# Kernel tuning notes

Measured on AMD Instinct MI355X. Metric: run time of the kernel, lower is better.

## Reference

```python
import math
import jax, jax.numpy as jnp
from jax import lax

D_MODEL = 1024
BATCH = 8
SEQ = 4096
DEPTH = 1

GRID_W = 64
CTX_LEN = 256
N_MLA_HEADS = 8
QK_NOPE_DIM = 64
QK_ROPE_DIM = 32
V_HEAD_DIM = 64
Q_LORA_RANK = 384
KV_LORA_RANK = 256
MLA_WIDTH = N_MLA_HEADS * V_HEAD_DIM
S5_WIDTH = D_MODEL - MLA_WIDTH
S5_GROUP = 16
S5_GROUPS = S5_WIDTH // S5_GROUP
S5_STATE = 64
DT_MIN = 1e-3
DT_MAX = 1e-1
KV_END = Q_LORA_RANK + KV_LORA_RANK
ROPE_END = KV_END + QK_ROPE_DIM
D_IN = ROPE_END + S5_WIDTH
D_FF = ((8 * D_MODEL + 3 * 256 - 1) // (3 * 256)) * 256
ROPE_THETA = 10000.0
Q_BLOCK = 128
NORM_EPS = 1e-6
DN_ALPHA = (2.0 * DEPTH) ** 0.25
DN_BETA = (8.0 * DEPTH) ** -0.25


def layer_norm(x, g=None, b=None):
    xf = x.astype(jnp.float32)
    mu = xf.mean(-1, keepdims=True)
    var = jnp.square(xf - mu).mean(-1, keepdims=True)
    y = (xf - mu) * lax.rsqrt(var + NORM_EPS)
    if g is not None:
        y = y * g.astype(jnp.float32) + b.astype(jnp.float32)
    return y.astype(x.dtype)


def rms_norm(x, g):
    xf = x.astype(jnp.float32)
    y = xf * lax.rsqrt(jnp.mean(xf * xf, -1, keepdims=True) + NORM_EPS)
    return (y * g.astype(jnp.float32)).astype(x.dtype)


def adaln(cond, w_ada, b_ada):
    return jnp.split(jax.nn.silu(cond) @ w_ada + b_ada, 6, axis=-1)


def modulate(x, shift, scale):
    return layer_norm(x) * (1 + scale) + shift


def axial_rope(rows):
    row = jnp.repeat(jnp.arange(rows), GRID_W).astype(jnp.float32)
    col = jnp.tile(jnp.arange(GRID_W), rows).astype(jnp.float32)
    n_freq = QK_ROPE_DIM // 4
    freqs = ROPE_THETA ** (-jnp.arange(n_freq, dtype=jnp.float32) / n_freq)
    ang = jnp.concatenate([row[:, None] * freqs, col[:, None] * freqs], axis=-1)
    return jnp.cos(ang), jnp.sin(ang)


def rope2d(x, cos, sin):
    xr = x.astype(jnp.float32).reshape(x.shape[:-1] + (QK_ROPE_DIM // 2, 2))
    x0, x1 = xr[..., 0], xr[..., 1]
    out = jnp.stack([x0 * cos - x1 * sin, x0 * sin + x1 * cos], axis=-1)
    return out.reshape(x.shape).astype(x.dtype)


def mla_queries(p, q_norm_g, w_uq):
    q_c = rms_norm(p[..., :Q_LORA_RANK], q_norm_g)
    q = jnp.einsum('blr,rhe->blhe', q_c, w_uq)
    return q[..., :QK_NOPE_DIM], q[..., QK_NOPE_DIM:]


def mla_keys(p, kv_norm_g, w_uk, w_uv):
    kv_c = rms_norm(p[..., Q_LORA_RANK:KV_END], kv_norm_g)
    k_rope = p[..., KV_END:ROPE_END]
    k_nope = jnp.einsum('blr,rhe->blhe', kv_c, w_uk)
    v = jnp.einsum('blr,rhe->blhe', kv_c, w_uv)
    return k_nope, k_rope, v


def block_attention(q_nope, q_rope, k_nope, k_rope, v):
    b, lq = q_nope.shape[:2]
    nb = lq // Q_BLOCK
    scale = (QK_NOPE_DIM + QK_ROPE_DIM) ** -0.5

    def blocks(t):
        return jnp.moveaxis(t.reshape((b, nb, Q_BLOCK) + t.shape[2:]), 1, 0)

    def one_block(qs):
        qn, qr = qs
        s = jnp.einsum('bqhe,bkhe->bhqk', qn, k_nope) + jnp.einsum('bqhe,bke->bhqk', qr, k_rope)
        p = jax.nn.softmax(s.astype(jnp.float32) * scale, axis=-1).astype(v.dtype)
        return jnp.einsum('bhqk,bkhe->bqhe', p, v)

    o = lax.map(one_block, (blocks(q_nope), blocks(q_rope)))
    return jnp.moveaxis(o, 0, 1).reshape(b, lq, MLA_WIDTH)


def s5_discretise(lam_re, lam_im, log_dt, b_re, b_im):
    lam_re, lam_im = lam_re.astype(jnp.float32), lam_im.astype(jnp.float32)
    b_re, b_im = b_re.astype(jnp.float32), b_im.astype(jnp.float32)
    dt = jnp.exp(log_dt.astype(jnp.float32))[:, None]
    mag = jnp.exp(lam_re * dt)
    a_re, a_im = mag * jnp.cos(lam_im * dt), mag * jnp.sin(lam_im * dt)
    den = lam_re * lam_re + lam_im * lam_im
    f_re = ((a_re - 1) * lam_re + a_im * lam_im) / den
    f_im = (a_im * lam_re - (a_re - 1) * lam_im) / den
    bb_re = f_re[..., None] * b_re - f_im[..., None] * b_im
    bb_im = f_re[..., None] * b_im + f_im[..., None] * b_re
    return a_re, a_im, bb_re, bb_im


def complex_affine_combine(e1, e2):
    a1r, a1i, b1r, b1i = e1
    a2r, a2i, b2r, b2i = e2
    return (a2r * a1r - a2i * a1i,
            a2r * a1i + a2i * a1r,
            a2r * b1r - a2i * b1i + b2r,
            a2r * b1i + a2i * b1r + b2i)


def s5_states(u, a_re, a_im, bb_re, bb_im, reverse, h0=None):
    if reverse:
        u = jnp.flip(u, 0)
    bu_re = jnp.einsum('lbgc,gpc->lbgp', u, bb_re)
    bu_im = jnp.einsum('lbgc,gpc->lbgp', u, bb_im)
    if h0 is not None:
        bu_re = bu_re.at[0].add(a_re * h0[0] - a_im * h0[1])
        bu_im = bu_im.at[0].add(a_re * h0[1] + a_im * h0[0])
    n = u.shape[0]
    a_seq_re = jnp.broadcast_to(a_re, (n, 1) + a_re.shape)
    a_seq_im = jnp.broadcast_to(a_im, (n, 1) + a_im.shape)
    _, _, h_re, h_im = lax.associative_scan(complex_affine_combine, (a_seq_re, a_seq_im, bu_re, bu_im), axis=0)
    if reverse:
        h_re, h_im = jnp.flip(h_re, 0), jnp.flip(h_im, 0)
    return h_re, h_im


def s5_readout(h, c_re, c_im):
    h_re, h_im = h
    return (jnp.einsum('lbgp,gcp->lbgc', h_re, c_re.astype(jnp.float32))
            - jnp.einsum('lbgp,gcp->lbgc', h_im, c_im.astype(jnp.float32)))


def s5_glu(y, w_glu, b_glu):
    l, b = y.shape[:2]
    y = jnp.swapaxes(y.reshape(l, b, S5_WIDTH), 0, 1)
    z = jax.nn.gelu(y)
    return z * jax.nn.sigmoid(z @ w_glu.astype(jnp.float32) + b_glu.astype(jnp.float32))


def to_groups(u):
    return jnp.swapaxes(u, 0, 1).reshape(u.shape[1], u.shape[0], S5_GROUPS, S5_GROUP).astype(jnp.float32)


def s5_mixer(u_lat, u_ctx, lp, with_ctx_out):
    ul, uc = to_groups(u_lat), to_groups(u_ctx)
    d = lp['s5_d'].astype(jnp.float32).reshape(S5_GROUPS, S5_GROUP)
    y_lat = ul * d
    y_ctx = uc * d if with_ctx_out else None
    for direction, reverse in ((0, False), (1, True)):
        a_re, a_im, bb_re, bb_im = s5_discretise(lp['s5_lambda_re'][direction], lp['s5_lambda_im'][direction],
                                                 lp['s5_log_dt'][direction], lp['s5_b_re'][direction],
                                                 lp['s5_b_im'][direction])
        h_ctx = s5_states(uc, a_re, a_im, bb_re, bb_im, reverse)
        edge = 0 if reverse else -1
        h_lat = s5_states(ul, a_re, a_im, bb_re, bb_im, reverse, h0=(h_ctx[0][edge], h_ctx[1][edge]))
        y_lat = y_lat + s5_readout(h_lat, lp['s5_c_re'][direction], lp['s5_c_im'][direction])
        if with_ctx_out:
            y_ctx = y_ctx + s5_readout(h_ctx, lp['s5_c_re'][direction], lp['s5_c_im'][direction])
    out_lat = s5_glu(y_lat, lp['s5_w_glu'], lp['s5_b_glu']).astype(u_lat.dtype)
    out_ctx = s5_glu(y_ctx, lp['s5_w_glu'], lp['s5_b_glu']).astype(u_ctx.dtype) if with_ctx_out else None
    return out_lat, out_ctx


def mixer_sublayer(u_lat, u_ctx, lp, cos, sin, with_ctx_out):
    p_lat = u_lat @ lp['w_in']
    p_ctx = u_ctx @ lp['w_in']
    qn, qr = mla_queries(p_lat, lp['q_norm_g'], lp['w_uq'])
    qr = rope2d(qr, cos[:, None, :], sin[:, None, :])
    kn, kr, v = mla_keys(p_lat, lp['kv_norm_g'], lp['w_uk'], lp['w_uv'])
    kr = rope2d(kr, cos, sin)
    kn_c, kr_c, v_c = mla_keys(p_ctx, lp['kv_norm_g'], lp['w_uk'], lp['w_uv'])
    att_lat = block_attention(qn, qr, jnp.concatenate([kn_c, kn], 1), jnp.concatenate([kr_c, kr], 1),
                              jnp.concatenate([v_c, v], 1))
    s5_lat, s5_ctx = s5_mixer(p_lat[..., ROPE_END:], p_ctx[..., ROPE_END:], lp, with_ctx_out)
    y_lat = jnp.concatenate([att_lat, s5_lat], axis=-1) @ lp['w_out']
    y_ctx = None
    if with_ctx_out:
        qn_c, qr_c = mla_queries(p_ctx, lp['q_norm_g'], lp['w_uq'])
        att_ctx = block_attention(qn_c, qr_c, kn_c, kr_c, v_c)
        y_ctx = jnp.concatenate([att_ctx, s5_ctx], axis=-1) @ lp['w_out']
    return y_lat, y_ctx


def swiglu(u, w_gate_up, w_down):
    gate, up = jnp.split(u @ w_gate_up, 2, axis=-1)
    return (jax.nn.silu(gate) * up) @ w_down


def trunk_layer(x, ctx, mod_lat, mod_ctx, lp, cos, sin, with_ctx_out):
    sh1, sc1, g1, sh2, sc2, g2 = mod_lat
    csh1, csc1, cg1, csh2, csc2, cg2 = mod_ctx
    y_lat, y_ctx = mixer_sublayer(modulate(x, sh1, sc1), modulate(ctx, csh1, csc1), lp, cos, sin, with_ctx_out)
    x = layer_norm(DN_ALPHA * x + g1 * y_lat, lp['ln1_g'], lp['ln1_b'])
    x = layer_norm(DN_ALPHA * x + g2 * swiglu(modulate(x, sh2, sc2), lp['w_gate_up'], lp['w_down']),
                   lp['ln2_g'], lp['ln2_b'])
    if with_ctx_out:
        ctx = layer_norm(DN_ALPHA * ctx + cg1 * y_ctx, lp['ln1_g'], lp['ln1_b'])
        ctx = layer_norm(DN_ALPHA * ctx + cg2 * swiglu(modulate(ctx, csh2, csc2), lp['w_gate_up'], lp['w_down']),
                         lp['ln2_g'], lp['ln2_b'])
    return x, ctx


def setup_inputs(seed: int = 0) -> dict:
    key = jax.random.key(seed)
    ks = iter(jax.random.split(key, 29))
    f32 = jnp.float32

    def nrm(shape, scale):
        return jax.random.normal(next(ks), shape, f32) * scale

    lam_re = -0.5 + nrm((DEPTH, 2, S5_GROUPS, S5_STATE), 0.01)
    lam_im = jnp.pi * jnp.arange(S5_STATE, dtype=f32) + nrm((DEPTH, 2, S5_GROUPS, S5_STATE), 0.01)
    return {
        'x': nrm((BATCH, SEQ, D_MODEL), 1.0),
        'c': nrm((BATCH, D_MODEL), 1.0),
        'ctx': nrm((BATCH, CTX_LEN, D_MODEL), 1.0),
        'c_ctx': nrm((D_MODEL,), 1.0),
        'w_ada': nrm((DEPTH, D_MODEL, 6 * D_MODEL), D_MODEL ** -0.5),
        'b_ada': nrm((DEPTH, 6 * D_MODEL), 0.02),
        'w_in': nrm((DEPTH, D_MODEL, D_IN), D_MODEL ** -0.5),
        'q_norm_g': 1.0 + nrm((DEPTH, Q_LORA_RANK), 0.02),
        'kv_norm_g': 1.0 + nrm((DEPTH, KV_LORA_RANK), 0.02),
        'w_uq': nrm((DEPTH, Q_LORA_RANK, N_MLA_HEADS, QK_NOPE_DIM + QK_ROPE_DIM), Q_LORA_RANK ** -0.5),
        'w_uk': nrm((DEPTH, KV_LORA_RANK, N_MLA_HEADS, QK_NOPE_DIM), KV_LORA_RANK ** -0.5),
        'w_uv': nrm((DEPTH, KV_LORA_RANK, N_MLA_HEADS, V_HEAD_DIM), KV_LORA_RANK ** -0.5 * DN_BETA),
        's5_lambda_re': lam_re,
        's5_lambda_im': lam_im,
# ... rest of the reference not shown
```

## Files before the change

### kernel.hip

```cpp
#include <hip/hip_runtime.h>
#include <hip/hip_cooperative_groups.h>
#include <hip/hip_bf16.h>
#include <cstdio>
#include <cstdint>
#include <cmath>
namespace cg = cooperative_groups;

namespace pg8 {
#define PG8_LAS __attribute__((address_space(3)))
typedef unsigned short bf16_t;
typedef short bf16x8 __attribute__((ext_vector_type(8)));
typedef float f32x4 __attribute__((ext_vector_type(4)));
typedef float f32x2 __attribute__((ext_vector_type(2)));
typedef unsigned u32x4 __attribute__((ext_vector_type(4)));
constexpr int BM = 256, BK = 64, HALF = 128, HTB = HALF * BK * 2, STAGE_BYTES = 8 * HTB, NXCD = 8, WGM = 8;

__host__ __device__ __forceinline__ int lds_byte(int r, int c) { const int st = (r >> 4) * 2 + (c >> 5), rr = r & 15, cc = c & 31, ob = rr * 64 + cc * 2; return st * 1024 + (ob ^ (((ob >> 9) & 1) << 5)); }
__host__ __device__ __forceinline__ void stage_rc(int b, int& R, int& C) { const int st = b / 1024, sb = b % 1024, swz = sb ^ (((sb >> 9) & 1) << 5); R = (st >> 1) * 16 + swz / 64; C = (st & 1) * 32 + (swz % 64) / 2; }
__host__ __device__ __forceinline__ int perm32(int rho) { const int n = rho >> 4, i = rho & 15; return 8 * (i >> 2) + 4 * n + (i & 3); }

struct Unit { int pm, pn; };
struct Gemm { const bf16_t* A; const bf16_t* Bt; int K, lda, ldb; };

struct StaticOrder {
// ... 351 lines not shown
using bf16x8 = __attribute__((ext_vector_type(8))) short;
using s16x4 = __attribute__((ext_vector_type(4))) short;
using f32x16 = __attribute__((ext_vector_type(16))) float;
constexpr int NW = 8, QBLK = 32, KVBLK = 64;
constexpr float SCALE = 0.10206207261596577f;
constexpr float THR = 8.f;
constexpr int SHM_V = KVBLK * 64 * 2, SHM_K = KVBLK * 256;
#define KSWZ(row, colB) ((row) * 256 + ((colB) ^ (((row) & 7) << 4)))
#define SBAR() __builtin_amdgcn_sched_barrier(0)
__device__ __forceinline__ int crow(int r, int hi) { return (r & 3) + 8 * (r >> 2) + 4 * hi; }
__device__ __forceinline__ unsigned cvtpk(float lo, float hi) { unsigned r; asm volatile("v_cvt_pk_bf16_f32 %0, %1, %2" : "=v"(r) : "v"(lo), "v"(hi)); return r; }

__device__ __forceinline__ void partialSM(f32x16& p0, f32x16& p1, float& m_reg, float& mn, float& alpha) {
  constexpr float C = SCALE * 1.4426950408889634f;
  float pmax = p0[0];
#pragma unroll
  for (int r = 1; r < 16; ++r) pmax = fmaxf(pmax, p0[r]);
#pragma unroll
  for (int r = 0; r < 16; ++r) pmax = fmaxf(pmax, p1[r]);
  { auto rr = __builtin_amdgcn_permlane32_swap(__float_as_uint(pmax), __float_as_uint(pmax), false, false);
    pmax = fmaxf(__uint_as_float(rr[0]), __uint_as_float(rr[1])); }
  if (__builtin_expect(__all(pmax - m_reg <= THR / SCALE), 1)) { mn = m_reg; alpha = 1.f; }
  else { mn = fmaxf(m_reg, pmax); alpha = __builtin_amdgcn_exp2f((m_reg - mn) * C); m_reg = mn; }
  float mnC = -mn * C;
#pragma unroll
  for (int r = 0; r < 16; ++r) p0[r] = fmaf(p0[r], C, mnC);
#pragma unroll
  for (int r = 0; r < 16; ++r) p1[r] = fmaf(p1[r], C, mnC);
#pragma unroll
  for (int r = 0; r < 16; ++r) p0[r] = __builtin_amdgcn_exp2f(p0[r]);
}
__device__ __forceinline__ void finishSM(f32x16& p0, f32x16& p1, float alpha, float& l_reg, bf16x8& pa0, bf16x8& pa1, bf16x8& pa2, bf16x8& pa3) {
#pragma unroll
  for (int r = 0; r < 16; ++r) p1[r] = __builtin_amdgcn_exp2f(p1[r]);
  float ps = 0;
#pragma unroll
  for (int r = 0; r < 16; ++r) ps += p0[r];
#pragma unroll
  for (int r = 0; r < 16; ++r) ps += p1[r];
  { auto rr = __builtin_amdgcn_permlane32_swap(__float_as_uint(ps), __float_as_uint(ps), false, false);
    ps = __uint_as_float(rr[0]) + __uint_as_float(rr[1]); }
  l_reg = l_reg * alpha + ps;
#define PK4(P, BASE, OUT) do { unsigned a0 = cvtpk(P[BASE + 0], P[BASE + 1]), a1 = cvtpk(P[BASE + 2], P[BASE + 3]);   \
    unsigned b0 = cvtpk(P[BASE + 4], P[BASE + 5]), b1 = cvtpk(P[BASE + 6], P[BASE + 7]);                              \
    auto r0 = __builtin_amdgcn_permlane32_swap(a0, b0, false, false); auto r1 = __builtin_amdgcn_permlane32_swap(a1, b1, false, false); \
    u32x4 w = {r0[0], r1[0], r0[1], r1[1]}; OUT = *reinterpret_cast<bf16x8*>(&w); } while (0)
  PK4(p0, 0, pa0); PK4(p0, 8, pa1); PK4(p1, 0, pa2); PK4(p1, 8, pa3);
#undef PK4
}
__device__ __forceinline__ void qkt(f32x16& p0, f32x16& p1, const char* Ks, const bf16x8* qr, int r32, int hi) {
  p0 = f32x16{}; p1 = f32x16{};
#pragma unroll
  for (int d0 = 0; d0 < 6; ++d0) { const int cb = (d0 * 16 + hi * 8) * 2;
    bf16x8 b0 = *reinterpret_cast<const bf16x8*>(Ks + KSWZ(r32, cb));
    bf16x8 b1 = *reinterpret_cast<const bf16x8*>(Ks + KSWZ(32 + r32, cb));
    p0 = __builtin_amdgcn_mfma_f32_32x32x16_bf16(b0, qr[d0], p0, 0, 0, 0);
    p1 = __builtin_amdgcn_mfma_f32_32x32x16_bf16(b1, qr[d0], p1, 0, 0, 0); }
}
__device__ __forceinline__ int v_st(int k, int c) { const int kk = (k & ~0xC) | ((k & 4) << 1) | ((k & 8) >> 1); return ((kk >> 3) * 2 + (c >> 5)) * 512 + ((kk & 7) * 32 + (c & 31)) * 2; }
__device__ __forceinline__ int v_rd_base(int lane) { return ((lane & 3) << 3) | (((lane >> 2) & 3) << 6) | (((lane >> 4) & 1) << 5) | (((lane >> 5) & 1) << 8); }
constexpr int v_rd_off(int d0, int ks, int half) { return d0 * 512 + ks * 2048 + half * 1024; }
template <int OFF> __device__ __forceinline__ s16x4 tr_read(int vb) {
  s16x4 r; asm volatile("ds_read_b64_tr_b16 %0, %1 offset:%2" : "=&v"(r) : "v"(vb), "i"(OFF) : "memory"); return r;
}
template <int D0> __device__ __forceinline__ void pv_one(f32x16& od, int vb, bf16x8 pa0, bf16x8 pa1, bf16x8 pa2, bf16x8 pa3) {
  const s16x4 l0 = tr_read<v_rd_off(D0, 0, 0)>(vb), h0 = tr_read<v_rd_off(D0, 0, 1)>(vb), l1 = tr_read<v_rd_off(D0, 1, 0)>(vb), h1 = tr_read<v_rd_off(D0, 1, 1)>(vb);
  const s16x4 l2 = tr_read<v_rd_off(D0, 2, 0)>(vb), h2 = tr_read<v_rd_off(D0, 2, 1)>(vb), l3 = tr_read<v_rd_off(D0, 3, 0)>(vb), h3 = tr_read<v_rd_off(D0, 3, 1)>(vb);
  asm volatile("s_waitcnt lgkmcnt(0)" ::: "memory"); SBAR();
#define PK(L, H) (bf16x8){L[0], L[1], L[2], L[3], H[0], H[1], H[2], H[3]}
  od = __builtin_amdgcn_mfma_f32_32x32x16_bf16(pa0, PK(l0, h0), od, 0, 0, 0);
  od = __builtin_amdgcn_mfma_f32_32x32x16_bf16(pa1, PK(l1, h1), od, 0, 0, 0);
  od = __builtin_amdgcn_mfma_f32_32x32x16_bf16(pa2, PK(l2, h2), od, 0, 0, 0);
  od = __builtin_amdgcn_mfma_f32_32x32x16_bf16(pa3, PK(l3, h3), od, 0, 0, 0);
#undef PK
}
__device__ __forceinline__ void pv_d0(f32x16* o, int vb, bf16x8 pa0, bf16x8 pa1, bf16x8 pa2, bf16x8 pa3) {
  pv_one<0>(o[0], vb, pa0, pa1, pa2, pa3); pv_one<1>(o[1], vb, pa0, pa1, pa2, pa3);
}

__device__ __forceinline__ void attn_unit(const bf16_t* __restrict__ Qb, const bf16_t* __restrict__ Kh, const bf16_t* __restrict__ Vh, bf16_t* __restrict__ Ob, char* lds) {
  int tid_ = threadIdx.x; asm volatile("" : "+v"(tid_));
  const int tid = tid_, wid = tid >> 6, lane = tid & 63, r32 = lane & 31, hi = lane >> 5;
  char* V_lds = lds; char* K_lds = lds + 2 * SHM_V;
  float* ws = (float*)(lds + 2 * SHM_V + 2 * SHM_K) + wid * 64; float* li_l = ws; float* al_l = ws + 32;
  float m_reg = -1e30f, l_reg = 0; f32x16 o[2] = {}; bf16x8 qr[6];
  const bf16_t* Qw = Qb + (size_t)(wid * QBLK + r32) * 96 + hi * 8;
#pragma unroll
  for (int d0 = 0; d0 < 6; ++d0) qr[d0] = *reinterpret_cast<const bf16x8*>(Qw + d0 * 16);
  const int kc0 = tid, kc1 = 512 + (tid & 255);
  const int kst0 = KSWZ(kc0 / 12, (kc0 % 12) * 16), kst1 = KSWZ(kc1 / 12, (kc1 % 12) * 16);
  const int vst0 = v_st(tid >> 3, (tid & 7) * 8);
  const int vb0 = (int)(uintptr_t)V_lds + v_rd_base(lane);
  const char* Kg = (const char*)Kh; const char* Vg = (const char*)Vh;
  struct { bf16x8 k0, k1, v0; } sr_[2];
#define SLOAD(i, t) do { const char* kb_ = Kg + (size_t)(t) * 12288; const char* vb_ = Vg + (size_t)(t) * 8192; \
    sr_[i].k0 = *reinterpret_cast<const bf16x8*>(kb_ + kc0 * 16); sr_[i].k1 = *reinterpret_cast<const bf16x8*>(kb_ + kc1 * 16); sr_[i].v0 = *reinterpret_cast<const bf16x8*>(vb_ + tid * 16); } while (0)
#define SWRITE(b, i) do { *(bf16x8*)(V_lds + (b) * SHM_V + vst0) = sr_[i].v0; *(bf16x8*)(K_lds + (b) * SHM_K + kst0) = sr_[i].k0; \
    if (wid < 4) *(bf16x8*)(K_lds + (b) * SHM_K + kst1) = sr_[i].k1; } while (0)
#define SWAIT() asm volatile("s_waitcnt vmcnt(3)" ::: "memory")
#define RESC(a) do { if (__any((a) < 1.f)) { if (hi == 0) al_l[r32] = (a); asm volatile("s_waitcnt lgkmcnt(0)" ::: "memory"); \
    _Pragma("unroll") for (int d = 0; d < 2; ++d) _Pragma("unroll") for (int r = 0; r < 16; ++r) o[d][r] *= al_l[crow(r, hi)]; } } while (0)
  f32x16 pA0, pA1, pB0, pB1; float mnA, mnB, alA, alB; bf16x8 pa0, pa1, pa2, pa3; constexpr int NT = LK / KVBLK;
  SLOAD(0, 0); asm volatile("s_waitcnt vmcnt(0)" ::: "memory"); SWRITE(0, 0); __syncthreads();
  qkt(pA0, pA1, K_lds, qr, r32, hi); partialSM(pA0, pA1, m_reg, mnA, alA);
  SLOAD(1, 1); SLOAD(0, 2);
  SWAIT(); SWRITE(1, 1); __syncthreads();
  for (int j = 1; j + 1 < NT; j += 2) {
    SBAR(); qkt(pB0, pB1, K_lds + SHM_K, qr, r32, hi);
    finishSM(pA0, pA1, alA, l_reg, pa0, pa1, pa2, pa3); SBAR();
    SLOAD(1, j + 2); SBAR();
    pv_d0(o, vb0, pa0, pa1, pa2, pa3); partialSM(pB0, pB1, m_reg, mnB, alB);
    __syncthreads(); SWAIT(); SWRITE(0, 0);
    RESC(alB); __syncthreads();
    SBAR(); qkt(pA0, pA1, K_lds, qr, r32, hi);
    finishSM(pB0, pB1, alB, l_reg, pa0, pa1, pa2, pa3); SBAR();
    if (j + 3 < NT) SLOAD(0, j + 3); SBAR();
    pv_d0(o, vb0 + SHM_V, pa0, pa1, pa2, pa3); partialSM(pA0, pA1, m_reg, mnA, alA);
    __syncthreads(); SWAIT(); SWRITE(1, 1);
    RESC(alA); __syncthreads();
  }
  SBAR(); qkt(pB0, pB1, K_lds + SHM_K, qr, r32, hi);
  finishSM(pA0, pA1, alA, l_reg, pa0, pa1, pa2, pa3); SBAR();
  pv_d0(o, vb0, pa0, pa1, pa2, pa3); partialSM(pB0, pB1, m_reg, mnB, alB);
  __syncthreads(); RESC(alB);
  finishSM(pB0, pB1, alB, l_reg, pa0, pa1, pa2, pa3); SBAR();
  pv_d0(o, vb0 + SHM_V, pa0, pa1, pa2, pa3);
  if (hi == 0) li_l[r32] = l_reg; asm volatile("s_waitcnt lgkmcnt(0)" ::: "memory");
  float rli[16];
#pragma unroll
  for (int r = 0; r < 16; ++r) rli[r] = __builtin_amdgcn_rcpf(li_l[crow(r, hi)]);
  bf16_t* Ow = Ob + (size_t)(wid * QBLK) * DM;
#pragma unroll
  for (int r = 0; r < 16; ++r) { const int orow = crow(r, hi);
#pragma unroll
    for (int d0 = 0; d0 < 2; ++d0) { const unsigned w = cvtpk(o[d0][r] * rli[r], 0.f); Ow[(size_t)orow * DM + d0 * 32 + r32] = (bf16_t)(w & 0xffffu); } }
  __syncthreads();
#undef SLOAD
#undef SWRITE
#undef SWAIT
#undef RESC
}
#undef SBAR
}

#define LAS __attribute__((address_space(3)))
__device__ __forceinline__ float wave_sum(float v) {
#pragma unroll
    for (int o = 1; o < 64; o <<= 1) v += __shfl_xor(v, o);
    return v;
}
__device__ __forceinline__ unsigned pk2(float lo, float hi) { return pg8::cvt_pk_bf16(lo, hi); }

__device__ __forceinline__ void transpose_item(const float* W, int N, bf16_t* WT, int ldt, int k0, int n0, int drow0, const float* kscale, float* scr, int lane) {
#pragma unroll 8
    for (int i = 0; i < 32; ++i) { const int kk = 2 * i + (lane >> 5); float v = W[(size_t)(k0 + kk) * N + n0 + (lane & 31)]; if (kscale) v *= kscale[k0 + kk]; scr[kk * 33 + (lane & 31)] = v; }
    asm volatile("s_waitcnt lgkmcnt(0)" ::: "memory");
    const int c = lane & 7;
#pragma unroll
    for (int j = 0; j < 4; ++j) { const int n = (lane >> 3) + 8 * j; const float* s = scr + (8 * c) * 33 + n;
        u32x4 o; o.x = pk2(s[0 * 33], s[1 * 33]); o.y = pk2(s[2 * 33], s[3 * 33]); o.z = pk2(s[4 * 33], s[5 * 33]); o.w = pk2(s[6 * 33], s[7 * 33]);
        *(u32x4*)(WT + (size_t)(drow0 + n) * ldt + k0 + 8 * c) = o; }
    asm volatile("s_waitcnt lgkmcnt(0)" ::: "memory");
}

__device__ __forceinline__ void row_stats(const f32x4 (&v)[4], float& mean, float& rstd) {
    float s = 0.f;
#pragma unroll
    for (int j = 0; j < 4; ++j) s += (v[j][0] + v[j][1]) + (v[j][2] + v[j][3]);
    mean = wave_sum(s) * (1.f / DM); float s2 = 0.f;
#pragma unroll
    for (int j = 0; j < 4; ++j) { const f32x4 d = v[j] - mean; s2 += (d[0] * d[0] + d[1] * d[1]) + (d[2] * d[2] + d[3] * d[3]); }
    rstd = 1.f / sqrtf(wave_sum(s2) * (1.f / DM) + EPS);
}

#ifndef PHASES
#define PHASES 0xFFF
#endif
constexpr int NWAVES = 8, NTHREADS = 512, LDS_BYTES = 147456;

__global__ void __launch_bounds__(NTHREADS, 2) hymba_fwd(Params P) {
    extern __shared__ __attribute__((aligned(16))) unsigned char lds[];
    cg::grid_group grid = cg::this_grid();
    const int G = gridDim.x, bx = blockIdx.x;
    const int vcu = (G % 8 == 0) ? (bx % 8) * (G / 8) + bx / 8 : bx;
    const int NGW = G * NWAVES; const long NGT = (long)G * NTHREADS;
#define PHASE_IDS int tid_ = threadIdx.x; asm volatile("" : "+v"(tid_)); const int tid = tid_, lane = tid & 63, wave = __builtin_amdgcn_readfirstlane(tid >> 6); \
    const int gw = vcu * NWAVES + wave; const long gt = (long)bx * NTHREADS + tid; (void)lane; (void)gw; (void)gt;
    unsigned char* ws = P.ws;
    const float* x = P.in[0]; const float* cnd = P.in[1]; const float* ctx = P.in[2]; const float* cctx = P.in[3];
    const float* w_ada = P.in[4]; const float* b_ada = P.in[5];
    float* mods = (float*)(ws + WS_MODS); f32x2v* rope = (f32x2v*)(ws + WS_ROPE); f32x2v* AP = (f32x2v*)(ws + WS_AP); f32x2v* BBAR = (f32x2v*)(ws + WS_BBAR);
    float* KT = (float*)(ws + WS_KT); float* SS = (float*)(ws + WS_SS);
    bf16_t* WIN = (bf16_t*)(ws + WS_WIN); bf16_t* WUQ = (bf16_t*)(ws + WS_WUQ); bf16_t* WKV = (bf16_t*)(ws + WS_WKV); bf16_t* WGLU = (bf16_t*)(ws + WS_WGLU);
    bf16_t* WOUT = (bf16_t*)(ws + WS_WOUT); bf16_t* WGU = (bf16_t*)(ws + WS_WGU); bf16_t* WDN = (bf16_t*)(ws + WS_WDN);
    bf16_t* FM = (bf16_t*)(ws + WS_FM); bf16_t* ME = (bf16_t*)(ws + WS_ME); bf16_t* XN = (bf16_t*)(ws + WS_XN);
    bf16_t* HB = (bf16_t*)(ws + WS_H); bf16_t* PQ = (bf16_t*)(ws + WS_PQ); bf16_t* PKV = (bf16_t*)(ws + WS_PKV); bf16_t* A2 = (bf16_t*)(ws + WS_A2);
    float* LB = (float*)(ws + WS_LB); bf16_t* Qb = (bf16_t*)(ws + WS_Q); bf16_t* Kb = (bf16_t*)(ws + WS_K); bf16_t* Vb = (bf16_t*)(ws + WS_V);
    bf16_t* Zb = (bf16_t*)(ws + WS_Z); bf16_t* CAT = (bf16_t*)(ws + WS_CAT);
    PG8_LAS unsigned char* ldsl = (PG8_LAS unsigned char*)lds;

    if (PHASES & (1 << 0)) {
    PHASE_IDS
    if (bx < 192) {
        float* sc = (float*)lds;
        float* red = (float*)lds + 9 * 1024;
        for (int i = tid; i < 9 * 1024; i += NTHREADS) { const int r = i >> 10, k = i & 1023; const float v = r < 8 ? cnd[r * 1024 + k] : cctx[k]; sc[i] = v / (1.f + __expf(-v)); }
        __syncthreads();
        const int j = tid & 31, kk = tid >> 5, col = bx * 32 + j;
        float a[9];
#pragma unroll
        for (int r = 0; r < 9; ++r) a[r] = 0.f;
        for (int k = kk; k < 1024; k += 16) { const float w = w_ada[(size_t)k * 6144 + col];
#pragma unroll
            for (int r = 0; r < 9; ++r) a[r] += sc[r * 1024 + k] * w; }
#pragma unroll
        for (int r = 0; r < 9; ++r) red[(kk * 9 + r) * 32 + j] = a[r];
        __syncthreads();
        if (tid < 288) { const int r = tid >> 5, jj = tid & 31; float s = 0.f;
#pragma unroll
            for (int q = 0; q < 16; ++q) s += red[(q * 9 + r) * 32 + jj];
            mods[r * 6144 + bx * 32 + jj] = s + b_ada[bx * 32 + jj]; }
        __syncthreads();
    }
    {
        float* scr = (float*)(lds + wave * 16384);
        constexpr int NITEMS = 592 + 144 + 64 + 64 + 128 + 512 + 2816 + 1408;
        for (int it = gw; it < NITEMS; it += NGW) {
            int r = it;
            if (r < 592) { const int kb = r / 37, nb = r % 37; transpose_item(P.in[6], DIN, WIN, 1024, 64 * kb, 32 * nb, 32 * nb, nullptr, scr, lane); continue; } r -= 592;
            if (r < 144) { const int kb = r / 24, nb = r % 24; transpose_item(P.in[9], 768, WUQ, QLR, 64 * kb, 32 * nb, 32 * nb, P.in[7], scr, lane); continue; } r -= 144;
            if (r < 64) { const int kb = r / 16, nb = r % 16; transpose_item(P.in[10], 512, WKV, KVLR, 64 * kb, 32 * nb, 32 * nb, P.in[8], scr, lane); continue; } r -= 64;
            if (r < 64) { const int kb = r / 16, nb = r % 16; transpose_item(P.in[11], 512, WKV, KVLR, 64 * kb, 32 * nb, 512 + 32 * nb, P.in[8], scr, lane); continue; } r -= 64;
            if (r < 128) { const int kb = r / 16, nb = r % 16; transpose_item(P.in[20], 512, WGLU, 512, 64 * kb, 32 * nb, 32 * nb, nullptr, scr, lane); continue; } r -= 128;
            if (r < 512) { const int kb = r / 32, nb = r % 32; transpose_item(P.in[22], 1024, WOUT, 1024, 64 * kb, 32 * nb, 32 * nb, nullptr, scr, lane); continue; } r -= 512;
            if (r < 2816) { const int kb = r / 176, nb = r % 176, n0 = 32 * nb; const int n1 = n0 < DFF ? n0 : n0 - DFF; const int dr = (n1 >> 7) * 256 + (n1 & 127) + (n0 < DFF ? 0 : 128);
                transpose_item(P.in[25], 2 * DFF, WGU, 1024, 64 * kb, n0, dr, nullptr, scr, lane); continue; } r -= 2816;
            { const int kb = r / 32, nb = r % 32; transpose_item(P.in[26], 1024, WDN, DFF, 64 * kb, 32 * nb, 32 * nb, nullptr, scr, lane); }
        }
    }
    for (long i = gt; i < 96 * 1024 / 8; i += NGT) *(u32x4*)(WIN + (size_t)DIN * 1024 + i * 8) = (u32x4){0u, 0u, 0u, 0u};
    for (long i = gt; i < SEQ * 16; i += NGT) {
        const int l = (int)(i >> 4), pi = (int)(i & 15), f = pi & 7; const double pos = pi < 8 ? (double)(l >> 6) : (double)(l & 63);
        const double ang = pos * pow(10000.0, -(double)f / 8.0);
        rope[i] = (f32x2v){(float)cos(ang), (float)sin(ang)};
    }
    for (long i = gt; i < S5G * 2 * S5P * 33; i += NGT) {
        const int d = (int)(i % 33); const int r = (int)(i / 33), p = r & 63, dir = (r >> 6) & 1, g = r >> 7;
        const int li = (dir * S5G + g) * S5P + p;
        const double dt = exp((double)P.in[14][dir * S5G + g]), lr = (double)P.in[12][li], lim = (double)P.in[13][li];
        const double mag = exp(lr * dt * d), ang = lim * dt * d;
        AP[i] = (f32x2v){(float)(mag * cos(ang)), (float)(mag * sin(ang))};
    }
    for (long i = gt; i < S5G * 2 * S5P; i += NGT) {
        const int p = (int)(i & 63), dir = (int)((i >> 6) & 1), g = (int)(i >> 7);
        const int li = (dir * S5G + g) * S5P + p;
        const double dt = exp((double)P.in[14][dir * S5G + g]), lr = (double)P.in[12][li], lim = (double)P.in[13][li];
        const double mag = exp(lr * dt), are = mag * cos(lim * dt), aim = mag * sin(lim * dt), den = lr * lr + lim * lim;
        const double fre = ((are - 1.0) * lr + aim * lim) / den, fim = (aim * lr - (are - 1.0) * lim) / den;
#pragma unroll 4
        for (int c = 0; c < 16; ++c) { const double br = (double)P.in[15][(size_t)li * 16 + c], bi = (double)P.in[16][(size_t)li * 16 + c];
            BBAR[i * 16 + c] = (f32x2v){(float)(fre * br - fim * bi), (float)(fre * bi + fim * br)}; }
    }
    }
    grid.sync();

    if (PHASES & (1 << 1)) {
    PHASE_IDS
    for (int row = gw; row < MALL; row += NGW) {
        const bool latr = row < MLAT; const float* src = latr ? x + (size_t)row * DM : ctx + (size_t)(row - MLAT) * DM; const int r = latr ? (row >> 12) : 8;
        const f32x4* xr = (const f32x4*)src + lane; f32x4 v[4];
#pragma unroll
        for (int j = 0; j < 4; ++j) v[j] = xr[64 * j];
        float mean, rstd; row_stats(v, mean, rstd);
        const f32x4* sh = (const f32x4*)(mods + r * 6144) + lane; const f32x4* scl = (const f32x4*)(mods + r * 6144 + 1024) + lane;
        unsigned long long* o8 = (unsigned long long*)(XN + (size_t)row * DM) + lane;
#pragma unroll
        for (int j = 0; j < 4; ++j) { const f32x4 s_ = sh[64 * j], c_ = scl[64 * j]; const f32x4 y = (v[j] - mean) * rstd * (c_ + 1.0f) + s_;
            o8[64 * j] = (unsigned long long)pk2(y[0], y[1]) | ((unsigned long long)pk2(y[2], y[3]) << 32); }
    }
    for (long i = gt; i < (long)S5G * 256 * 64; i += NGT) {
        const int c8 = (int)(i & 1), j = (int)((i >> 1) & 31), r = (int)((i >> 6) & 255), g = (int)(i >> 14);
        const int ri = r & 1, p = (r >> 1) & 63, dir = r >> 7;
        const int ab = ((g * 2 + dir) * S5P + p);
        const f32x2v a = AP[ab * 33 + (dir == 0 ? 31 - j : j)];
        float o[8];
#pragma unroll
        for (int c = 0; c < 8; ++c) { const f32x2v bb = BBAR[(size_t)ab * 16 + c8 * 8 + c]; o[c] = ri == 0 ? a.x * bb.x - a.y * bb.y : a.x * bb.y + a.y * bb.x; }
        u32x4 w; w.x = pk2(o[0], o[1]); w.y = pk2(o[2], o[3]); w.z = pk2(o[4], o[5]); w.w = pk2(o[6], o[7]);
        *(u32x4*)(FM + ((size_t)g * 256 + r) * 512 + j * 16 + c8 * 8) = w;
    }
    for (long i = gt; i < (long)S5G * 512 * 32; i += NGT) {
        const int q = (int)(i & 31), rr = (int)((i >> 5) & 511), g = (int)(i >> 14);
        const int dir = q >> 4, p0 = (q & 15) * 4, ti = rr >> 4, co = rr & 15;
        float o[8];
#pragma unroll
        for (int k = 0; k < 4; ++k) { const int p = p0 + k; const size_t ci = ((size_t)(dir * S5G + g) * 16 + co) * S5P + p;
            const float cr = P.in[17][ci], cim = P.in[18][ci];
            const f32x2v a = AP[((g * 2 + dir) * S5P + p) * 33 + (dir == 0 ? ti + 1 : 32 - ti)];
            o[2 * k] = cr * a.x - cim * a.y; o[2 * k + 1] = -(cr * a.y + cim * a.x); }
        u32x4 w; w.x = pk2(o[0], o[1]); w.y = pk2(o[2], o[3]); w.z = pk2(o[4], o[5]); w.w = pk2(o[6], o[7]);
        *(u32x4*)(ME + ((size_t)g * 512 + rr) * 768 + 512 + dir * 128 + p0 * 2) = w;
    }
    for (long i = gt; i < (long)S5G * 2 * 32 * 256; i += NGT) {
        const int ci = (int)(i & 15), co = (int)((i >> 4) & 15), d = (int)((i >> 8) & 31), dir = (int)((i >> 13) & 1), g = (int)(i >> 14);
        float s = 0.f;
        for (int p = 0; p < S5P; ++p) { const size_t cidx = ((size_t)(dir * S5G + g) * 16 + co) * S5P + p; const float cr = P.in[17][cidx], cim = P.in[18][cidx];
            const int ab = (g * 2 + dir) * S5P + p; const f32x2v a = AP[ab * 33 + d], bb = BBAR[(size_t)ab * 16 + ci];
            const float gr = cr * a.x - cim * a.y, gi = cr * a.y + cim * a.x; s += gr * bb.x - gi * bb.y; }
        KT[i] = s;
    }
    }
    grid.sync();

    if (PHASES & (1 << 2)) {
    PHASE_IDS
    for (long i = gt; i < (long)S5G * 512 * 64; i += NGT) {
        const int c8 = (int)(i & 1), j = (int)((i >> 1) & 31), rr = (int)((i >> 6) & 511), g = (int)(i >> 15);
        const int ti = rr >> 4, co = rr & 15;
        float o[8];
#pragma unroll
        for (int k = 0; k < 8; ++k) o[k] = 0.f;
        if (j <= ti) { const float* kp = KT + ((((size_t)g * 2 + 0) * 32 + (ti - j)) * 16 + co) * 16 + c8 * 8;
#pragma unroll
            for (int k = 0; k < 8; ++k) o[k] += kp[k]; }
        if (j >= ti) { const float* kp = KT + ((((size_t)g * 2 + 1) * 32 + (j - ti)) * 16 + co) * 16 + c8 * 8;
#pragma unroll
            for (int k = 0; k < 8; ++k) o[k] += kp[k]; }
        if (j == ti && (co >> 3) == c8) { const float dv = P.in[19][g * 16 + co];
#pragma unroll
            for (int k = 0; k < 8; ++k) if (k == (co & 7)) o[k] += dv; }
        u32x4 w; w.x = pk2(o[0], o[1]); w.y = pk2(o[2], o[3]); w.z = pk2(o[4], o[5]); w.w = pk2(o[6], o[7]);
        *(u32x4*)(ME + ((size_t)g * 512 + rr) * 768 + j * 16 + c8 * 8) = w;
    }
    __syncthreads();
    {
        pg8::Gemm g{XN, WIN, 1024, 1024, 1024}; pg8::StaticOrder S; S.init(MALL, 1280, G, bx);
        EpiIn E{PQ, PKV, SS, Kb, A2, rope};
        pg8::gemm_phase<EpiIn, pg8::StaticOrder, true>(ldsl, g, S, E);
    }
    }
    grid.sync();

    if (PHASES & (1 << 3)) {
    PHASE_IDS
#ifndef DSEL
#define DSEL 7
#endif
    if (DSEL & 1) {
        pg8::Gemm g{A2, FM, 512, 768, 512}; SchedS1 S{G, (bx + G - 96) % G};
        EpiS1 E{LB};
        pg8::gemm_phase<EpiS1, SchedS1, true>(ldsl, g, S, E);
    }
    if (DSEL & 2) {
        pg8::Gemm g{PQ, WUQ, QLR, QLR, QLR}; pg8::StaticOrder S; S.init(MLAT, 768, G, bx);
        EpiQ E{Qb, SS, rope};
        pg8::gemm_phase<EpiQ, pg8::StaticOrder, true>(ldsl, g, S, E);
    }
    if (DSEL & 4) {
        pg8::Gemm g{PKV, WKV, KVLR, KVLR, KVLR}; pg8::StaticOrder S; S.init(MALL, 1024, G, bx);
        EpiKV E{Kb, Vb, SS};
        pg8::gemm_phase<EpiKV, pg8::StaticOrder, true>(ldsl, g, S, E);
    }
    }
    grid.sync();

    if (PHASES & (1 << 4)) {
    PHASE_IDS
    for (long i = gt; i < (long)S5G * NB * 2 * S5P; i += NGT) {
        const int p = (int)(i & 63), dir = (int)((i >> 6) & 1), b = (int)((i >> 7) & 7), g = (int)(i >> 10);
        const f32x2v at = AP[((g * 2 + dir) * S5P + p) * 33 + 32];
        float hr = 0.f, hi_ = 0.f;
        const size_t colL = dir * 128 + p * 2;
        for (int s0 = 0; s0 < 136; s0 += 8) {
            f32x2v lv[8]; int nn[8];
#pragma unroll
            for (int k = 0; k < 8; ++k) { const int s = s0 + k;
                int n; if (dir == 0) n = s < 8 ? 1024 + b * 8 + s : b * 128 + (s - 8); else n = s < 8 ? 1024 + b * 8 + (7 - s) : b * 128 + (135 - s);
                nn[k] = n; lv[k] = *(const f32x2v*)(LB + ((size_t)g * NCH + n) * 256 + colL); }
#pragma unroll
            for (int k = 0; k < 8; ++k) {
                *(unsigned*)(A2 + ((size_t)g * NCH + nn[k]) * 768 + 512 + colL) = pk2(hr, hi_);
                const float nr = at.x * hr - at.y * hi_ + lv[k].x, ni = at.x * hi_ + at.y * hr + lv[k].y; hr = nr; hi_ = ni;
            }
        }
    }
    }
    grid.sync();

    if (PHASES & (1 << 5)) {
    PHASE_IDS
    {
        pg8::Gemm g{A2, ME, 768, 768, 768}; SchedS2 S{G, bx};
        EpiS2 E{Zb};
        pg8::gemm_phase<EpiS2, SchedS2, true>(ldsl, g, S, E);
    }
    __syncthreads();
    for (int i = 0; i < 4; ++i) {
        const int ui = i * G + vcu; if (ui >= NB * NH * 16) break;
        const int bh = ui >> 4, qb = ui & 15, b = bh >> 3, h = bh & 7;
        att::attn_unit(Qb + ((size_t)bh * SEQ + qb * 256) * 96, Kb + (size_t)bh * LK * 96, Vb + (size_t)bh * LK * 64,
                       CAT + ((size_t)b * SEQ + qb * 256) * DM + h * 64, (char*)lds);
    }
    }
    grid.sync();

    if (PHASES & (1 << 6)) {
    PHASE_IDS
    {
        pg8::Gemm g{Zb, WGLU, 512, 512, 512}; pg8::StaticOrder S; S.init(MLAT, 512, G, bx);
        EpiGlu E{Zb, CAT, P.in[21]};
        pg8::gemm_phase<EpiGlu, pg8::StaticOrder, true>(ldsl, g, S, E);
    }
    }
    grid.sync();

    if (PHASES & (1 << 7)) {
    PHASE_IDS
    {
        pg8::Gemm g{CAT, WOUT, 1024, 1024, 1024}; pg8::StaticOrder S; S.init(MLAT, 1024, G, bx);
        EpiRes E{x, P.out, mods + 2048};
        pg8::gemm_phase<EpiRes, pg8::StaticOrder, true>(ldsl, g, S, E);
    }
    }
    grid.sync();

    if (PHASES & (1 << 8)) {
    PHASE_IDS
    for (int row = gw; row < MLAT; row += NGW) {
        const int r = row >> 12;
        f32x4* xr = (f32x4*)(P.out + (size_t)row * DM) + lane; f32x4 v[4];
#pragma unroll
        for (int j = 0; j < 4; ++j) v[j] = xr[64 * j];
        float mean, rstd; row_stats(v, mean, rstd);
        const f32x4* gp = (const f32x4*)P.in[23] + lane; const f32x4* bp = (const f32x4*)P.in[24] + lane;
#pragma unroll
        for (int j = 0; j < 4; ++j) { v[j] = (v[j] - mean) * rstd * gp[64 * j] + bp[64 * j]; xr[64 * j] = v[j]; }
        row_stats(v, mean, rstd);
        const f32x4* sh = (const f32x4*)(mods + r * 6144 + 3072) + lane; const f32x4* scl = (const f32x4*)(mods + r * 6144 + 4096) + lane;
        unsigned long long* o8 = (unsigned long long*)(XN + (size_t)row * DM) + lane;
#pragma unroll
        for (int j = 0; j < 4; ++j) { const f32x4 s_ = sh[64 * j], c_ = scl[64 * j]; const f32x4 y = (v[j] - mean) * rstd * (c_ + 1.0f) + s_;
            o8[64 * j] = (unsigned long long)pk2(y[0], y[1]) | ((unsigned long long)pk2(y[2], y[3]) << 32); }
    }
    }
    grid.sync();

    if (PHASES & (1 << 9)) {
    PHASE_IDS
    {
        pg8::Gemm g{XN, WGU, 1024, 1024, 1024}; pg8::StaticOrder S; S.init(MLAT, 2 * DFF, G, bx);
        EpiGU E{HB};
        pg8::gemm_phase<EpiGU, pg8::StaticOrder, true>(ldsl, g, S, E);
    }
    }
    grid.sync();

    if (PHASES & (1 << 10)) {
    PHASE_IDS
    {
        pg8::Gemm g{HB, WDN, DFF, DFF, DFF}; pg8::StaticOrder S; S.init(MLAT, 1024, G, bx);
        EpiRes E{P.out, P.out, mods + 5120};
        pg8::gemm_phase<EpiRes, pg8::StaticOrder, true>(ldsl, g, S, E);
    }
    }
    grid.sync();

    if (PHASES & (1 << 11)) {
    PHASE_IDS
    for (int row = gw; row < MLAT; row += NGW) {
        f32x4* xr = (f32x4*)(P.out + (size_t)row * DM) + lane; f32x4 v[4];
#pragma unroll
        for (int j = 0; j < 4; ++j) v[j] = xr[64 * j];
        float mean, rstd; row_stats(v, mean, rstd);
        const f32x4* gp = (const f32x4*)P.in[27] + lane; const f32x4* bp = (const f32x4*)P.in[28] + lane;
#pragma unroll
        for (int j = 0; j < 4; ++j) xr[64 * j] = (v[j] - mean) * rstd * gp[64 * j] + bp[64 * j];
    }
    }
}

extern "C" void kernel_launch(void* const* d_in, const int* in_sizes, int n_in, void* d_out, int out_size, void* d_ws, size_t ws_size, hipStream_t stream) {
    static int grid = 0;
    if (grid == 0) {
        if (n_in != 29 || in_sizes[0] != MLAT * DM || out_size != MLAT * DM || ws_size < WS_END) {
            fprintf(stderr, "kernel_launch: unexpected shapes: n_in %d in0 %d out %d ws %zu (need >= %zu)\n", n_in, n_in > 0 ? in_sizes[0] : -1, out_size, ws_size, (size_t)WS_END); grid = -1; return; }
        int dev = 0, cus = 0, per_cu = 0;
        if (hipGetDevice(&dev) != hipSuccess || hipDeviceGetAttribute(&cus, hipDeviceAttributeMultiprocessorCount, dev) != hipSuccess) { grid = -1; return; }
        if (hipFuncSetAttribute((const void*)hymba_fwd, hipFuncAttributeMaxDynamicSharedMemorySize, LDS_BYTES) != hipSuccess) { fprintf(stderr, "kernel_launch: hipFuncSetAttribute failed\n"); grid = -1; return; }
        if (hipOccupancyMaxActiveBlocksPerMultiprocessor(&per_cu, (const void*)hymba_fwd, NTHREADS, LDS_BYTES) != hipSuccess || per_cu < 1) { fprintf(stderr, "kernel_launch: occupancy query says %d\n", per_cu); per_cu = 1; }
        (void)hipGetLastError();
        grid = cus * per_cu;
    }
    if (grid < 0) return;
    Params p{};
    for (int i = 0; i < 29; ++i) p.in[i] = (const float*)d_in[i];
    p.out = (float*)d_out; p.ws = (unsigned char*)d_ws;
    void* args[] = {&p};
    hipError_t e = hipLaunchCooperativeKernel((const void*)hymba_fwd, dim3(grid), dim3(NTHREADS), args, LDS_BYTES, stream);
    if (e != hipSuccess) fprintf(stderr, "kernel_launch: cooperative launch failed: %s (grid %d)\n", hipGetErrorString(e), grid);
}
```

Measured before the change: 1.972 ms.

## Replace grid.sync with hierarchical XCD barrier and restructure S5 kernel/scan phases

Swaps most cooperative grid.sync calls for a custom two-level barrier: blocks first meet on per-XCD counters, then one leader per XCD meets at a top-level counter. The aim is to cut cross-die synchronisation cost between phases. The S5 kernel-tensor build is rewritten to stage C, A and B through LDS per work item, and the diagonal scan becomes a two-level segmented scan across waves instead of a serial 136-step loop per thread. The adaLN weight loads and the transpose loop are also unrolled more. The custom barrier brings risks of spin timeouts, incorrect memory ordering, and reliance on XCC id registers.

```diff
diff --git a/kernel.hip b/kernel.hip
--- a/kernel.hip
+++ b/kernel.hip
@@ -527,7 +527,7 @@
 __device__ __forceinline__ unsigned pk2(float lo, float hi) { return pg8::cvt_pk_bf16(lo, hi); }
 
 __device__ __forceinline__ void transpose_item(const float* W, int N, bf16_t* WT, int ldt, int k0, int n0, int drow0, const float* kscale, float* scr, int lane) {
-#pragma unroll 8
+#pragma unroll
     for (int i = 0; i < 32; ++i) { const int kk = 2 * i + (lane >> 5); float v = W[(size_t)(k0 + kk) * N + n0 + (lane & 31)]; if (kscale) v *= kscale[k0 + kk]; scr[kk * 33 + (lane & 31)] = v; }
     asm volatile("s_waitcnt lgkmcnt(0)" ::: "memory");
     const int c = lane & 7;
@@ -548,6 +548,67 @@
     rstd = 1.f / sqrtf(wave_sum(s2) * (1.f / DM) + EPS);
 }
 
+
+#define XB_TMO      128
+#define XB_XCNT(j)  (256  + 64 * (j))
+#define XB_XSUB(j)  (1280 + 64 * (j))
+#define XB_XGEN(j)  (2304 + 64 * (j))
+#define XB_TOP      3328
+#define XB_TOPGEN   3392
+#define XCD_BAR_WORDS 3456
+#define XB_SPIN_CAP (1u << 22)
+__device__ __forceinline__ unsigned xb_ld(unsigned* p)              { return __hip_atomic_load(p, __ATOMIC_RELAXED, __HIP_MEMORY_SCOPE_AGENT); }
+__device__ __forceinline__ unsigned xb_add(unsigned* p, unsigned v) { return __hip_atomic_fetch_add(p, v, __ATOMIC_RELAXED, __HIP_MEMORY_SCOPE_AGENT); }
+__device__ __forceinline__ unsigned xb_xcc_id() { return (unsigned)__builtin_amdgcn_s_getreg((3 << 11) | 20) & 0xFu; }
+#define XB_SPIN(cond, bar) do { unsigned _sp = 0; while (cond) { __builtin_amdgcn_s_sleep(1); \
+    if ((++_sp & 255u) == 0u) { if (xb_ld(&(bar)[XB_TMO])) break; if (_sp > XB_SPIN_CAP) { atomicAdd(&(bar)[XB_TMO], 1u); break; } } } } while (0)
+struct XcdBarrier { unsigned* bar; unsigned x; volatile LAS unsigned* st; };
+__device__ __forceinline__ XcdBarrier xcd_barrier_post(unsigned* bar, volatile LAS unsigned* st) {
+    XcdBarrier b; b.bar = bar; b.x = xb_xcc_id(); b.st = st;
+    if (threadIdx.x == 0) (void)xb_add(&bar[XB_XCNT(b.x)], 1u);
+    return b;
+}
+__device__ __forceinline__ void xcd_barrier_complete(unsigned* bar, unsigned x, unsigned& nloc, unsigned& nx) {
+    const unsigned G = gridDim.x * gridDim.y * gridDim.z;
+    unsigned sum, cnt, mine, sp = 0u;
+    for (;;) {
+        sum = 0u; cnt = 0u; mine = 0u;
+#pragma unroll
+        for (unsigned j = 0; j < 16; ++j) { const unsigned c = xb_ld(&bar[XB_XCNT(j)]); sum += c; cnt += (c > 0u) ? 1u : 0u; mine = (j == x) ? c : mine; }
+        if (sum == G) break;
+        __builtin_amdgcn_s_sleep(1);
+        if ((++sp & 255u) == 0u) { if (xb_ld(&bar[XB_TMO])) break; if (sp > XB_SPIN_CAP) { atomicAdd(&bar[XB_TMO], 1u); break; } }
+    }
+    nloc = mine > 0u ? mine : 1u; nx = cnt > 0u ? cnt : 1u;
+}
+__device__ __forceinline__ void xcd_barrier(const XcdBarrier& b) {
+    asm volatile("s_waitcnt vmcnt(0)" ::: "memory");
+    __syncthreads();
+    if (threadIdx.x == 0) {
+        unsigned* bar = b.bar;
+        __builtin_amdgcn_s_waitcnt(0);
+        unsigned nloc = b.st[0], nx = b.st[1];
+        if (nloc == 0u) { xcd_barrier_complete(bar, b.x, nloc, nx); b.st[0] = nloc; b.st[1] = nx; }
+        const unsigned old = xb_add(&bar[XB_XSUB(b.x)], 1u);
+        const unsigned gen = old / nloc;
+        if (old + 1u == (gen + 1u) * nloc) {
+            __builtin_amdgcn_fence(__ATOMIC_RELEASE, "agent");
+            asm volatile("s_waitcnt vmcnt(0)" ::: "memory");
+            const unsigned og = xb_add(&bar[XB_TOP], 1u);
+            const unsigned tg = og / nx;
+            if (og + 1u == (tg + 1u) * nx) xb_add(&bar[XB_TOPGEN], 1u);
+            else XB_SPIN(xb_ld(&bar[XB_TOPGEN]) == tg, bar);
+            __builtin_amdgcn_fence(__ATOMIC_ACQUIRE, "agent");
+            xb_add(&bar[XB_XGEN(b.x)], 1u);
+            asm volatile("s_waitcnt vmcnt(0)" ::: "memory");
+        } else {
+            XB_SPIN(xb_ld(&bar[XB_XGEN(b.x)]) == gen, bar);
+            __builtin_amdgcn_fence(__ATOMIC_ACQUIRE, "agent");
+            asm volatile("s_waitcnt vmcnt(0)" ::: "memory");
+        }
+    }
+    __syncthreads();
+}
 #ifndef PHASES
 #define PHASES 0xFFF
 #endif
@@ -573,6 +634,9 @@
     float* LB = (float*)(ws + WS_LB); bf16_t* Qb = (bf16_t*)(ws + WS_Q); bf16_t* Kb = (bf16_t*)(ws + WS_K); bf16_t* Vb = (bf16_t*)(ws + WS_V);
     bf16_t* Zb = (bf16_t*)(ws + WS_Z); bf16_t* CAT = (bf16_t*)(ws + WS_CAT);
     PG8_LAS unsigned char* ldsl = (PG8_LAS unsigned char*)lds;
+    volatile LAS unsigned* MISC = (volatile LAS unsigned*)(ldsl + 131072 + 512);
+    if (threadIdx.x < 8) MISC[threadIdx.x] = 0u;
+    if (bx == 0) for (int i = threadIdx.x; i < XCD_BAR_WORDS; i += NTHREADS) ((unsigned*)ws)[i] = 0u;
 
     if (PHASES & (1 << 0)) {
     PHASE_IDS
@@ -585,9 +649,15 @@
         float a[9];
 #pragma unroll
         for (int r = 0; r < 9; ++r) a[r] = 0.f;
-        for (int k = kk; k < 1024; k += 16) { const float w = w_ada[(size_t)k * 6144 + col];
-#pragma unroll
-            for (int r = 0; r < 9; ++r) a[r] += sc[r * 1024 + k] * w; }
+        for (int k0 = kk; k0 < 1024; k0 += 256) {
+            float w[16];
+#pragma unroll
+            for (int q = 0; q < 16; ++q) w[q] = w_ada[(size_t)(k0 + 16 * q) * 6144 + col];
+#pragma unroll
+            for (int q = 0; q < 16; ++q)
+#pragma unroll
+                for (int r = 0; r < 9; ++r) a[r] += sc[r * 1024 + k0 + 16 * q] * w[q];
+        }
 #pragma unroll
         for (int r = 0; r < 9; ++r) red[(kk * 9 + r) * 32 + j] = a[r];
         __syncthreads();
@@ -638,6 +708,7 @@
     }
     }
     grid.sync();
+    const XcdBarrier xbar = xcd_barrier_post((unsigned*)ws, MISC);
 
     if (PHASES & (1 << 1)) {
     PHASE_IDS
@@ -676,16 +747,26 @@
         u32x4 w; w.x = pk2(o[0], o[1]); w.y = pk2(o[2], o[3]); w.z = pk2(o[4], o[5]); w.w = pk2(o[6], o[7]);
         *(u32x4*)(ME + ((size_t)g * 512 + rr) * 768 + 512 + dir * 128 + p0 * 2) = w;
     }
-    for (long i = gt; i < (long)S5G * 2 * 32 * 256; i += NGT) {
-        const int ci = (int)(i & 15), co = (int)((i >> 4) & 15), d = (int)((i >> 8) & 31), dir = (int)((i >> 13) & 1), g = (int)(i >> 14);
-        float s = 0.f;
-        for (int p = 0; p < S5P; ++p) { const size_t cidx = ((size_t)(dir * S5G + g) * 16 + co) * S5P + p; const float cr = P.in[17][cidx], cim = P.in[18][cidx];
-            const int ab = (g * 2 + dir) * S5P + p; const f32x2v a = AP[ab * 33 + d], bb = BBAR[(size_t)ab * 16 + ci];
-            const float gr = cr * a.x - cim * a.y, gi = cr * a.y + cim * a.x; s += gr * bb.x - gi * bb.y; }
-        KT[i] = s;
-    }
-    }
-    grid.sync();
+    __syncthreads();
+    for (int it = bx; it < S5G * 2 * 4; it += G) {
+        const int dq = it & 3, dir = (it >> 2) & 1, g = it >> 3;
+        f32x2v* sC = (f32x2v*)lds;
+        f32x2v* sA = sC + 1024;
+        f32x2v* sB = sA + 512;
+        for (int q = tid; q < 1024; q += NTHREADS) { const size_t ci_ = (size_t)(dir * S5G + g) * 1024 + q; sC[q] = (f32x2v){P.in[17][ci_], P.in[18][ci_]}; }
+        { const int p = tid >> 3, dl = tid & 7; sA[tid] = AP[((g * 2 + dir) * S5P + p) * 33 + dq * 8 + dl]; }
+        for (int q = tid; q < 1024; q += NTHREADS) sB[q] = BBAR[(size_t)(g * 2 + dir) * 1024 + q];
+        __syncthreads();
+        const int c4 = tid & 3, co = (tid >> 2) & 15, dl = tid >> 6;
+        float o[4] = {0.f, 0.f, 0.f, 0.f};
+        for (int p = 0; p < S5P; ++p) { const f32x2v cc = sC[co * 64 + p], a = sA[p * 8 + dl]; const float gr = cc.x * a.x - cc.y * a.y, gi = cc.x * a.y + cc.y * a.x;
+#pragma unroll
+            for (int k = 0; k < 4; ++k) { const f32x2v bb = sB[p * 16 + c4 * 4 + k]; o[k] += gr * bb.x - gi * bb.y; } }
+        *(f32x4*)(KT + ((((size_t)g * 2 + dir) * 32 + dq * 8 + dl) * 16 + co) * 16 + c4 * 4) = (f32x4){o[0], o[1], o[2], o[3]};
+        __syncthreads();
+    }
+    }
+    xcd_barrier(xbar);
 
     if (PHASES & (1 << 2)) {
     PHASE_IDS
@@ -714,7 +795,7 @@
         pg8::gemm_phase<EpiIn, pg8::StaticOrder, true>(ldsl, g, S, E);
     }
     }
-    grid.sync();
+    xcd_barrier(xbar);
 
     if (PHASES & (1 << 3)) {
     PHASE_IDS
@@ -737,30 +818,39 @@
         pg8::gemm_phase<EpiKV, pg8::StaticOrder, true>(ldsl, g, S, E);
     }
     }
-    grid.sync();
+    xcd_barrier(xbar);
 
     if (PHASES & (1 << 4)) {
     PHASE_IDS
-    for (long i = gt; i < (long)S5G * NB * 2 * S5P; i += NGT) {
-        const int p = (int)(i & 63), dir = (int)((i >> 6) & 1), b = (int)((i >> 7) & 7), g = (int)(i >> 10);
+    for (int it = bx; it < S5G * NB * 2; it += G) {
+        const int dir = it & 1, b = (it >> 1) & 7, g = it >> 4, p = lane, seg = wave;
         const f32x2v at = AP[((g * 2 + dir) * S5P + p) * 33 + 32];
+        f32x2v* sS = (f32x2v*)lds;
+        const size_t colL = dir * 128 + p * 2;
+        f32x2v lv[17]; int nn[17];
+#pragma unroll
+        for (int k = 0; k < 17; ++k) { const int s_ = seg * 17 + k;
+            int n; if (dir == 0) n = s_ < 8 ? 1024 + b * 8 + s_ : b * 128 + (s_ - 8); else n = s_ < 8 ? 1024 + b * 8 + (7 - s_) : b * 128 + (135 - s_);
+            nn[k] = n; lv[k] = *(const f32x2v*)(LB + ((size_t)g * NCH + n) * 256 + colL); }
         float hr = 0.f, hi_ = 0.f;
-        const size_t colL = dir * 128 + p * 2;
-        for (int s0 = 0; s0 < 136; s0 += 8) {
-            f32x2v lv[8]; int nn[8];
-#pragma unroll
-            for (int k = 0; k < 8; ++k) { const int s = s0 + k;
-                int n; if (dir == 0) n = s < 8 ? 1024 + b * 8 + s : b * 128 + (s - 8); else n = s < 8 ? 1024 + b * 8 + (7 - s) : b * 128 + (135 - s);
-                nn[k] = n; lv[k] = *(const f32x2v*)(LB + ((size_t)g * NCH + n) * 256 + colL); }
-#pragma unroll
-            for (int k = 0; k < 8; ++k) {
-                *(unsigned*)(A2 + ((size_t)g * NCH + nn[k]) * 768 + 512 + colL) = pk2(hr, hi_);
-                const float nr = at.x * hr - at.y * hi_ + lv[k].x, ni = at.x * hi_ + at.y * hr + lv[k].y; hr = nr; hi_ = ni;
-            }
+#pragma unroll
+        for (int k = 0; k < 17; ++k) { const float nr = at.x * hr - at.y * hi_ + lv[k].x, ni = at.x * hi_ + at.y * hr + lv[k].y; hr = nr; hi_ = ni; }
+        sS[seg * 64 + p] = (f32x2v){hr, hi_};
+        float pr = at.x, pi = at.y;
+#pragma unroll
+        for (int k = 0; k < 16; ++k) { const float nr = pr * at.x - pi * at.y, ni = pr * at.y + pi * at.x; pr = nr; pi = ni; }
+        __syncthreads();
+        hr = 0.f; hi_ = 0.f;
+        for (int q = 0; q < seg; ++q) { const f32x2v sv = sS[q * 64 + p]; const float nr = pr * hr - pi * hi_ + sv.x, ni = pr * hi_ + pi * hr + sv.y; hr = nr; hi_ = ni; }
+#pragma unroll
+        for (int k = 0; k < 17; ++k) {
+            *(unsigned*)(A2 + ((size_t)g * NCH + nn[k]) * 768 + 512 + colL) = pk2(hr, hi_);
+            const float nr = at.x * hr - at.y * hi_ + lv[k].x, ni = at.x * hi_ + at.y * hr + lv[k].y; hr = nr; hi_ = ni;
         }
-    }
-    }
-    grid.sync();
+        __syncthreads();
+    }
+    }
+    xcd_barrier(xbar);
 
     if (PHASES & (1 << 5)) {
     PHASE_IDS
@@ -770,6 +860,10 @@
         pg8::gemm_phase<EpiS2, SchedS2, true>(ldsl, g, S, E);
     }
     __syncthreads();
+#ifndef ATT_REP
+#define ATT_REP 1
+#endif
+    for (int rep = 0; rep < ATT_REP; ++rep)
     for (int i = 0; i < 4; ++i) {
         const int ui = i * G + vcu; if (ui >= NB * NH * 16) break;
         const int bh = ui >> 4, qb = ui & 15, b = bh >> 3, h = bh & 7;
@@ -777,7 +871,7 @@
                        CAT + ((size_t)b * SEQ + qb * 256) * DM + h * 64, (char*)lds);
     }
     }
-    grid.sync();
+    xcd_barrier(xbar);
 
     if (PHASES & (1 << 6)) {
     PHASE_IDS
@@ -787,7 +881,7 @@
         pg8::gemm_phase<EpiGlu, pg8::StaticOrder, true>(ldsl, g, S, E);
     }
     }
-    grid.sync();
+    xcd_barrier(xbar);
 
     if (PHASES & (1 << 7)) {
     PHASE_IDS
@@ -797,7 +891,7 @@
         pg8::gemm_phase<EpiRes, pg8::StaticOrder, true>(ldsl, g, S, E);
     }
     }
-    grid.sync();
+    xcd_barrier(xbar);
 
     if (PHASES & (1 << 8)) {
     PHASE_IDS
@@ -818,7 +912,7 @@
             o8[64 * j] = (unsigned long long)pk2(y[0], y[1]) | ((unsigned long long)pk2(y[2], y[3]) << 32); }
     }
     }
-    grid.sync();
+    xcd_barrier(xbar);
 
     if (PHASES & (1 << 9)) {
     PHASE_IDS
@@ -828,7 +922,7 @@
         pg8::gemm_phase<EpiGU, pg8::StaticOrder, true>(ldsl, g, S, E);
     }
     }
-    grid.sync();
+    xcd_barrier(xbar);
 
     if (PHASES & (1 << 10)) {
     PHASE_IDS
@@ -838,7 +932,7 @@
         pg8::gemm_phase<EpiRes, pg8::StaticOrder, true>(ldsl, g, S, E);
     }
     }
-    grid.sync();
+    xcd_barrier(xbar);
 
     if (PHASES & (1 << 11)) {
     PHASE_IDS
```

New measurement: 1.704 ms. 13.6% less time.
